# Optimization experiments

Hardware: AMD Instinct MI355X
Metric: run time of the kernel (lower is better)

The kernel has to match this reference:

```python
import jax, jax.numpy as jnp
from jax import lax
import numpy as np

D_MODEL = 1024
BATCH = 4
SEQ = 4096
DEPTH = 4

GRID_W = 64
EPS = 1e-6
NA_HEADS = 8
NA_HEAD_DIM = 64
NA_WIN_R = 8
NA_WIN_C = 16
NA_QCOLS = 16
NA_KCOLS = 2 * NA_WIN_C
GLA_HEADS = 4
GLA_DK = 64
GLA_DV = 128
GLA_GATE_RANK = 16
GLA_GATE_TAU = 16.0
GLA_CHUNK = 64
MLA_HEADS = 4
MLA_Q_RANK = 256
MLA_KV_RANK = 256
MLA_NOPE = 128
MLA_ROPE = 64
MLA_V = 128
MLA_QBLOCK = 128
ROPE_THETA = 10000.0
D_FF = 2816
N_BRANCH = 3
NA_W = NA_HEADS * NA_HEAD_DIM
GLA_QK_W = GLA_HEADS * GLA_DK
GLA_V_W = GLA_HEADS * GLA_DV
MLA_QK_HEAD = MLA_NOPE + MLA_ROPE
MLA_V_W = MLA_HEADS * MLA_V
IN_SPLITS = (NA_W, NA_W, NA_W,
             GLA_QK_W, GLA_QK_W, GLA_V_W, GLA_V_W, GLA_GATE_RANK, GLA_GATE_RANK,
             MLA_Q_RANK, MLA_KV_RANK, MLA_ROPE,
             N_BRANCH * D_MODEL)
D_IN = 6752


def rms_norm(x, g):
    xf = x.astype(jnp.float32)
    y = xf * lax.rsqrt(jnp.mean(xf * xf, axis=-1, keepdims=True) + EPS)
    return (y * g.astype(jnp.float32)).astype(x.dtype)


def swiglu(h, w1, w3, w2):
    return (jax.nn.silu(h @ w1) * (h @ w3)) @ w2


def split_cols(z, sizes):
    out, start = [], 0
    for n in sizes:
        out.append(z[..., start:start + n])
        start += n
    return out


def neighborhood_attention(q, k, v, rpb):
    B, S, H, d = q.shape
    rows = S // GRID_W
    win_r = min(NA_WIN_R, rows)
    nj = GRID_W // NA_QCOLS
    r = np.arange(rows)
    r0 = np.clip(r - win_r // 2, 0, rows - win_r)
    ridx = r0[:, None] + np.arange(win_r)
    j = np.arange(nj)
    k0 = np.clip(j * NA_QCOLS - NA_WIN_C // 2, 0, GRID_W - NA_KCOLS)
    cidx = k0[:, None] + np.arange(NA_KCOLS)
    qc = j[:, None] * NA_QCOLS + np.arange(NA_QCOLS)
    c0 = np.clip(qc - NA_WIN_C // 2, 0, GRID_W - NA_WIN_C)
    col_ok = (cidx[:, None, :] >= c0[..., None]) & (cidx[:, None, :] < c0[..., None] + NA_WIN_C)
    mask = np.broadcast_to(col_ok[:, :, None, :], (nj, NA_QCOLS, win_r, NA_KCOLS)).reshape(nj, NA_QCOLS, win_r * NA_KCOLS)
    dr = ridx - r[:, None] + (NA_WIN_R - 1)
    dc = np.clip(cidx[:, None, :] - qc[:, :, None] + (NA_WIN_C - 1), 0, 2 * NA_WIN_C - 2)
    bias = rpb[:, dr[:, None, None, :, None], dc[None, :, :, None, :]]
    bias = bias.reshape(H, rows, nj, NA_QCOLS, win_r * NA_KCOLS)

    ri = ridx[:, None, :, None]
    ci = cidx[None, :, None, :]
    kg = k.reshape(B, rows, GRID_W, H, d)[:, ri, ci].reshape(B, rows, nj, win_r * NA_KCOLS, H, d)
    vg = v.reshape(B, rows, GRID_W, H, d)[:, ri, ci].reshape(B, rows, nj, win_r * NA_KCOLS, H, d)
    qg = q.reshape(B, rows, nj, NA_QCOLS, H, d)
    s = jnp.einsum('brjqhd,brjkhd->bhrjqk', qg, kg).astype(jnp.float32) * (d ** -0.5)
    s = jnp.where(mask, s + bias.astype(jnp.float32), -1e30)
    p = jax.nn.softmax(s, axis=-1).astype(v.dtype)
    o = jnp.einsum('bhrjqk,brjkhd->brjqhd', p, vg)
    return o.reshape(B, S, H * d)


def gla_chunked(q, k, v, g, strict):
    B, H, S, dk = q.shape
    dv = v.shape[-1]
    n = S // GLA_CHUNK
    q = q.reshape(B, H, n, GLA_CHUNK, dk)
    k = k.reshape(B, H, n, GLA_CHUNK, dk)
    g = g.reshape(B, H, n, GLA_CHUNK, dk)
    v = v.reshape(B, H, n, GLA_CHUNK, dv)
    b = jnp.cumsum(g, axis=3)
    b_last = b[:, :, :, -1:, :]
    qe = q * jnp.exp(b)
    ke = k * jnp.exp(-b)
    k_end = k * jnp.exp(b_last - b)
    tri = np.tril(np.ones((GLA_CHUNK, GLA_CHUNK), dtype=bool), -1 if strict else 0)
    a = jnp.where(tri, jnp.einsum('bhnid,bhnjd->bhnij', qe, ke), 0.0)
    o_intra = jnp.einsum('bhnij,bhnjv->bhniv', a, v)
    upd = jnp.einsum('bhncd,bhncv->bhndv', k_end, v)
    decay = jnp.exp(b_last[:, :, :, 0, :])

    def step(state, inp):
        dec, u = inp
        return dec[..., None] * state + u, state

    init = jnp.zeros((B, H, dk, dv), q.dtype)
    _, s_prev = lax.scan(step, init, (jnp.moveaxis(decay, 2, 0), jnp.moveaxis(upd, 2, 0)))
    s_prev = jnp.moveaxis(s_prev, 0, 2)
    o = o_intra + jnp.einsum('bhnid,bhndv->bhniv', qe, s_prev)
    return o.reshape(B, H, S, dv)


def gla_bidirectional(q, k, v, g_fwd, g_bwd):
    t = lambda a: jnp.swapaxes(a.astype(jnp.float32), 1, 2)
    q, k, v, g_fwd, g_bwd = t(q), t(k), t(v), t(g_fwd), t(g_bwd)
    q = q * (GLA_DK ** -0.5)
    flip = lambda a: a[:, :, ::-1]
    o_f = gla_chunked(q, k, v, g_fwd, False)
    o_b = flip(gla_chunked(flip(q), flip(k), flip(v), flip(g_bwd), True))
    return jnp.swapaxes(o_f + o_b, 1, 2)


def rope_tables(S):
    half = MLA_ROPE // 2
    inv = ROPE_THETA ** (-jnp.arange(half, dtype=jnp.float32) / half)
    ang = jnp.arange(S, dtype=jnp.float32)[:, None] * inv[None, :]
    return jnp.cos(ang), jnp.sin(ang)


def apply_rope(x, cos, sin):
    xf = x.astype(jnp.float32)
    x1, x2 = xf[..., :MLA_ROPE // 2], xf[..., MLA_ROPE // 2:]
    c, s = cos[None, :, None, :], sin[None, :, None, :]
    return jnp.concatenate([x1 * c - x2 * s, x1 * s + x2 * c], axis=-1).astype(x.dtype)


def blocked_softmax_attention(q, k, v, scale):
    B, S, H, dq = q.shape
    nb = S // MLA_QBLOCK
    qb = jnp.moveaxis(q.reshape(B, nb, MLA_QBLOCK, H, dq), 1, 0)

    def one(qblk):
        s = jnp.einsum('bqhd,bkhd->bhqk', qblk, k).astype(jnp.float32) * scale
        p = jax.nn.softmax(s, axis=-1).astype(v.dtype)
        return jnp.einsum('bhqk,bkhd->bqhd', p, v)

    o = lax.map(one, qb)
    return jnp.moveaxis(o, 0, 1).reshape(B, S, H * v.shape[-1])


def mla_attention(c_q, c_kv, k_rope, cq_norm, ckv_norm, w_uq, w_ukv, q_norm, k_norm, cos, sin):
    B, S, _ = c_q.shape
    q = (rms_norm(c_q, cq_norm) @ w_uq).reshape(B, S, MLA_HEADS, MLA_QK_HEAD)
    kv = (rms_norm(c_kv, ckv_norm) @ w_ukv).reshape(B, S, MLA_HEADS, MLA_NOPE + MLA_V)
    k_nope, v = kv[..., :MLA_NOPE], kv[..., MLA_NOPE:]
    k_r = jnp.broadcast_to(k_rope[:, :, None, :], (B, S, MLA_HEADS, MLA_ROPE))
    k = jnp.concatenate([k_nope, k_r], axis=-1)
    q = rms_norm(q, q_norm)
    k = rms_norm(k, k_norm)
    q = jnp.concatenate([q[..., :MLA_NOPE], apply_rope(q[..., MLA_NOPE:], cos, sin)], axis=-1)
    k = jnp.concatenate([k[..., :MLA_NOPE], apply_rope(k[..., MLA_NOPE:], cos, sin)], axis=-1)
    return blocked_softmax_attention(q, k, v, MLA_QK_HEAD ** -0.5)


def setup_inputs(seed: int = 0) -> dict:
    key = jax.random.key(seed)
    ks = iter(jax.random.split(key, 32))
    L = DEPTH
    f32 = jnp.float32

    def w(shape, fan_in):
        return jax.random.normal(next(ks), shape, f32) * (fan_in ** -0.5)

    def gain(shape):
        return 1.0 + 0.05 * jax.random.normal(next(ks), shape, f32)

    def small(shape, scale, offset=0.0):
        return offset + scale * jax.random.normal(next(ks), shape, f32)

    return {
        "x": jax.random.normal(next(ks), (BATCH, SEQ, D_MODEL), f32),
        "ffn1_norm": gain((L, D_MODEL)),
        "ffn1_w1": w((L, D_MODEL, D_FF), D_MODEL),
        "ffn1_w3": w((L, D_MODEL, D_FF), D_MODEL),
        "ffn1_w2": w((L, D_FF, D_MODEL), D_FF),
        "mix_norm": gain((L, D_MODEL)),
        "w_in": w((L, D_MODEL, D_IN), D_MODEL),
        "na_q_norm": gain((L, NA_HEAD_DIM)),
        "na_k_norm": gain((L, NA_HEAD_DIM)),
        "na_rpb": small((L, NA_HEADS, 2 * NA_WIN_R - 1, 2 * NA_WIN_C - 1), 0.1),
        "gla_gf_up": w((L, GLA_GATE_RANK, GLA_QK_W), GLA_GATE_RANK),
        "gla_gf_bias": small((L, GLA_QK_W), 0.1, 2.0),
        "gla_gb_up": w((L, GLA_GATE_RANK, GLA_QK_W), GLA_GATE_RANK),
        "gla_gb_bias": small((L, GLA_QK_W), 0.1, 2.0),
        "gla_out_norm": gain((L, GLA_DV)),
        "mla_cq_norm": gain((L, MLA_Q_RANK)),
        "mla_ckv_norm": gain((L, MLA_KV_RANK)),
        "mla_w_uq": w((L, MLA_Q_RANK, MLA_HEADS * MLA_QK_HEAD), MLA_Q_RANK),
        "mla_w_ukv": w((L, MLA_KV_RANK, MLA_HEADS * (MLA_NOPE + MLA_V)), MLA_KV_RANK),
        "mla_q_norm": gain((L, MLA_QK_HEAD)),
        "mla_k_norm": gain((L, MLA_QK_HEAD)),
        "w_br_na": w((L, NA_W, D_MODEL), NA_W),
        "w_br_gla": w((L, GLA_V_W, D_MODEL), GLA_V_W),
        "w_br_mla": w((L, MLA_V_W, D_MODEL), MLA_V_W),
        "w_out": w((L, D_MODEL, D_MODEL), D_MODEL),
        "ffn2_norm": gain((L, D_MODEL)),
        "ffn2_w1": w((L, D_MODEL, D_FF), D_MODEL),
        "ffn2_w3": w((L, D_MODEL, D_FF), D_MODEL),
        "ffn2_w2": w((L, D_FF, D_MODEL), D_FF),
    }


def reference(x, ffn1_norm, ffn1_w1, ffn1_w3, ffn1_w2, mix_norm, w_in,
              na_q_norm, na_k_norm, na_rpb,
              gla_gf_up, gla_gf_bias, gla_gb_up, gla_gb_bias, gla_out_norm,
              mla_cq_norm, mla_ckv_norm, mla_w_uq, mla_w_ukv, mla_q_norm, mla_k_norm,
              w_br_na, w_br_gla, w_br_mla, w_out,
              ffn2_norm, ffn2_w1, ffn2_w3, ffn2_w2):
    B, S, D = x.shape
    cos, sin = rope_tables(S)
    for l in range(DEPTH):
        x = x + 0.5 * swiglu(rms_norm(x, ffn1_norm[l]), ffn1_w1[l], ffn1_w3[l], ffn1_w2[l])

        h = rms_norm(x, mix_norm[l])
        z = h @ w_in[l]
        (na_q, na_k, na_v, gq, gk, gv, gr, gfl, gbl, c_q, c_kv, k_rope, gates) = split_cols(z, IN_SPLITS)

        qa = rms_norm(na_q.reshape(B, S, NA_HEADS, NA_HEAD_DIM), na_q_norm[l])
        ka = rms_norm(na_k.reshape(B, S, NA_HEADS, NA_HEAD_DIM), na_k_norm[l])
        va = na_v.reshape(B, S, NA_HEADS, NA_HEAD_DIM)
        y_na = neighborhood_attention(qa, ka, va, na_rpb[l])

        g_f = jax.nn.log_sigmoid((gfl @ gla_gf_up[l] + gla_gf_bias[l]).astype(jnp.float32)) / GLA_GATE_TAU
        g_b = jax.nn.log_sigmoid((gbl @ gla_gb_up[l] + gla_gb_bias[l]).astype(jnp.float32)) / GLA_GATE_TAU
        o_gla = gla_bidirectional(gq.reshape(B, S, GLA_HEADS, GLA_DK), gk.reshape(B, S, GLA_HEADS, GLA_DK),
                                  gv.reshape(B, S, GLA_HEADS, GLA_DV),
                                  g_f.reshape(B, S, GLA_HEADS, GLA_DK), g_b.reshape(B, S, GLA_HEADS, GLA_DK))
        o_gla = rms_norm(o_gla, gla_out_norm[l]).astype(x.dtype).reshape(B, S, GLA_V_W)
        y_gla = o_gla * jax.nn.silu(gr)

        y_mla = mla_attention(c_q, c_kv, k_rope, mla_cq_norm[l], mla_ckv_norm[l], mla_w_uq[l], mla_w_ukv[l],
                              mla_q_norm[l], mla_k_norm[l], cos, sin)

        gt = jax.nn.sigmoid(gates.reshape(B, S, N_BRANCH, D))
        mixed = (gt[:, :, 0] * (y_na @ w_br_na[l])
                 + gt[:, :, 1] * (y_gla @ w_br_gla[l])
                 + gt[:, :, 2] * (y_mla @ w_br_mla[l]))
        x = x + mixed @ w_out[l]

        x = x + 0.5 * swiglu(rms_norm(x, ffn2_norm[l]), ffn2_w1[l], ffn2_w3[l], ffn2_w2[l])
    return x
```

## Files before the change

kernel.hip:

```cpp
#include <hip/hip_runtime.h>
#include <hip/hip_cooperative_groups.h>
#include <cstdio>
#include <cstdint>
namespace cg = cooperative_groups;

namespace pg8 {
#define PG8_LAS __attribute__((address_space(3)))
typedef unsigned short bf16_t;
typedef short bf16x8 __attribute__((ext_vector_type(8)));
typedef float f32x4 __attribute__((ext_vector_type(4)));
typedef unsigned u32x4 __attribute__((ext_vector_type(4)));
typedef unsigned u32x2 __attribute__((ext_vector_type(2)));
constexpr int BM = 256, BK = 64, HALF = 128, HTB = HALF * BK * 2  , STAGE_BYTES = 8 * HTB, NXCD = 8, WGM = 8;

__host__ __device__ __forceinline__ int lds_byte(int r, int c) { const int st = (r >> 4) * 2 + (c >> 5), rr = r & 15, cc = c & 31, ob = rr * 64 + cc * 2; return st * 1024 + (ob ^ (((ob >> 9) & 1) << 5)); }
__host__ __device__ __forceinline__ void stage_rc(int b, int& R, int& C) { const int st = b / 1024, sb = b % 1024, swz = sb ^ (((sb >> 9) & 1) << 5); R = (st >> 1) * 16 + swz / 64; C = (st & 1) * 32 + (swz % 64) / 2; }
__host__ __device__ __forceinline__ int perm32(int rho) { const int n = rho >> 4, i = rho & 15; return 8 * (i >> 2) + 4 * n + (i & 3); }

struct Unit { int pm, pn; };
struct Gemm { const bf16_t* A; const bf16_t* Bt; int M, N, K, lda, ldb; };

struct StaticOrder {
    int nM, nN, nwg, G, c;
    __host__ __device__ void init(int M, int N, int G_, int c_) { nM = M / BM; nN = N / BM; nwg = nM * nN; G = G_; c = c_; }
// ... 203 lines not shown
#undef PG8_SA
#undef PG8_SB
#undef PG8_STAGE
#undef PG8_LDA
#undef PG8_LDB
#undef PG8_MMA
#undef PG8_WAIT_V
#undef PG8_WAIT_L
#undef PG8_BAR
#undef PG8_SCHED
}
}

#define LAS __attribute__((address_space(3)))
typedef unsigned short bf16;
typedef unsigned v4u __attribute__((ext_vector_type(4)));
typedef unsigned v2u __attribute__((ext_vector_type(2)));
typedef float f32x4 __attribute__((ext_vector_type(4)));
typedef float f32x16 __attribute__((ext_vector_type(16)));
typedef short bf16x8 __attribute__((ext_vector_type(8)));
typedef short s16x4 __attribute__((ext_vector_type(4)));
typedef short v4i16_t __attribute__((ext_vector_type(4)));

constexpr int NWAVES = 8, NTHR = 512;
constexpr int M = 16384, DM = 1024, FF = 2816, DIN = 6752, ZP = 6912, SEQ = 4096, DEPTH = 4;
constexpr float EPS = 1e-6f, LOG2E = 1.4426950408889634f;
constexpr int ZQ_NA = 0, ZK_NA = 512, ZV_NA = 1024, ZGQ = 1536, ZGK = 1792, ZGV = 2048, ZGR = 2560, ZGFL = 3072, ZGBL = 3088, ZCQ = 3104, ZCKV = 3360, ZKR = 3616, ZGATE = 3680;
constexpr size_t MiB = 1u << 20;
constexpr size_t WS_WT = 1 * MiB, WS_XN = 57 * MiB, WS_Z = 89 * MiB, WS_QR = 305 * MiB, WS_KVR = 329 * MiB, WS_KF = 361 * MiB, WS_U = 385 * MiB, WS_DD = 449 * MiB, WS_END = 450 * MiB;
constexpr size_t WT_13A = 0, WT_2A = 11534336, WT_IN = 17301504, WT_UQ = 31457280, WT_UKV = 31850496, WT_BR = 32374784, WT_OUT = 35520512, WT_13B = 37617664, WT_2B = 49152000;
constexpr int LDS_BYTES = 135168;

struct Args { const float* in[29]; float* out; unsigned char* ws; };

#define LDS_WAIT() asm volatile("s_waitcnt lgkmcnt(0)" ::: "memory")
__device__ __forceinline__ unsigned pk2(float lo, float hi) { return pg8::cvt_pk_bf16(lo, hi); }
__device__ __forceinline__ float bf2f(bf16 h) { return __builtin_bit_cast(float, (unsigned)h << 16); }
__device__ __forceinline__ bf16 f2bf(float f) { return (bf16)(pk2(f, 0.f) & 0xffffu); }
__device__ __forceinline__ float wave_sum(float v) {
#pragma unroll
    for (int o = 1; o < 64; o <<= 1) v += __shfl_xor(v, o);
    return v;
}
__device__ __forceinline__ int opaque_tid() { int t = threadIdx.x; asm volatile("" : "+v"(t)); return t; }
__device__ __forceinline__ int crow(int r, int hi) { return (r & 3) + 8 * (r >> 2) + 4 * hi; }
__device__ __forceinline__ s16x4 vtr(const LAS char* p) { return __builtin_bit_cast(s16x4, __builtin_amdgcn_ds_read_tr16_b64_v4i16((LAS v4i16_t*)p)); }
__device__ __forceinline__ bf16x8 tr_frag(const LAS char* p0, const LAS char* p1) { const s16x4 a = vtr(p0), b = vtr(p1); return (bf16x8){a[0], a[1], a[2], a[3], b[0], b[1], b[2], b[3]}; }
__device__ __forceinline__ bf16x8 pack8(float a0, float a1, float a2, float a3, float a4, float a5, float a6, float a7) {
    v4u w; w.x = pk2(a0, a1); w.y = pk2(a2, a3); w.z = pk2(a4, a5); w.w = pk2(a6, a7); return __builtin_bit_cast(bf16x8, w);
}
#define MFMA32(a, b, c) __builtin_amdgcn_mfma_f32_32x32x16_bf16((a), (b), (c), 0, 0, 0)
#define MFMA16(a, b, c) __builtin_amdgcn_mfma_f32_16x16x32_bf16((a), (b), (c), 0, 0, 0)

__device__ __forceinline__ void tr_item(const float* __restrict__ W, int K, int N, bf16* WT, int k0, int n0, int drow0, LAS float* scr, int lane) {
#pragma unroll 8
    for (int i = 0; i < 32; ++i) { const int kk = 2 * i + (lane >> 5); scr[kk * 33 + (lane & 31)] = W[(size_t)(k0 + kk) * N + n0 + (lane & 31)]; }
    LDS_WAIT();
    const int c = lane & 7;
#pragma unroll
    for (int j = 0; j < 4; ++j) { const int n = (lane >> 3) + 8 * j; const LAS float* s = scr + (8 * c) * 33 + n;
        v4u o; o.x = pk2(s[0 * 33], s[1 * 33]); o.y = pk2(s[2 * 33], s[3 * 33]); o.z = pk2(s[4 * 33], s[5 * 33]); o.w = pk2(s[6 * 33], s[7 * 33]);
        *(v4u*)(WT + (size_t)(drow0 + n) * K + k0 + 8 * c) = o; }
    LDS_WAIT();
}
struct MatDesc { const float* W; bf16* WT; int K, N, mode, roff; };
__device__ __forceinline__ MatDesc mat_desc(int idx, int l, const Args& a, unsigned char* wt) {
    MatDesc d; d.mode = 0; d.roff = 0;
    switch (idx) {
    case 0:  d.W = a.in[2] + (size_t)l * DM * FF;  d.WT = (bf16*)(wt + WT_13A); d.K = DM; d.N = FF; d.mode = 1; d.roff = 0; break;
    case 1:  d.W = a.in[3] + (size_t)l * DM * FF;  d.WT = (bf16*)(wt + WT_13A); d.K = DM; d.N = FF; d.mode = 1; d.roff = 1; break;
    case 2:  d.W = a.in[4] + (size_t)l * FF * DM;  d.WT = (bf16*)(wt + WT_2A);  d.K = FF; d.N = DM; break;
    case 3:  d.W = a.in[6] + (size_t)l * DM * DIN; d.WT = (bf16*)(wt + WT_IN);  d.K = DM; d.N = DIN; break;
    case 4:  d.W = a.in[17] + (size_t)l * 256 * 768;  d.WT = (bf16*)(wt + WT_UQ);  d.K = 256; d.N = 768; break;
    case 5:  d.W = a.in[18] + (size_t)l * 256 * 1024; d.WT = (bf16*)(wt + WT_UKV); d.K = 256; d.N = 1024; break;
    case 6:  d.W = a.in[21] + (size_t)l * 512 * 1024; d.WT = (bf16*)(wt + WT_BR);  d.K = 512; d.N = 1024; d.roff = 0; break;
    case 7:  d.W = a.in[22] + (size_t)l * 512 * 1024; d.WT = (bf16*)(wt + WT_BR);  d.K = 512; d.N = 1024; d.roff = 1024; break;
    case 8:  d.W = a.in[23] + (size_t)l * 512 * 1024; d.WT = (bf16*)(wt + WT_BR);  d.K = 512; d.N = 1024; d.roff = 2048; break;
    case 9:  d.W = a.in[24] + (size_t)l * DM * DM;  d.WT = (bf16*)(wt + WT_OUT); d.K = DM; d.N = DM; break;
    case 10: d.W = a.in[26] + (size_t)l * DM * FF;  d.WT = (bf16*)(wt + WT_13B); d.K = DM; d.N = FF; d.mode = 1; d.roff = 0; break;
    case 11: d.W = a.in[27] + (size_t)l * DM * FF;  d.WT = (bf16*)(wt + WT_13B); d.K = DM; d.N = FF; d.mode = 1; d.roff = 1; break;
    default: d.W = a.in[28] + (size_t)l * FF * DM;  d.WT = (bf16*)(wt + WT_2B);  d.K = FF; d.N = DM; break;
    }
    return d;
}
__device__ __forceinline__ void convert_phase(const Args& a, int l, LAS unsigned char* lds) {
    const int tid = opaque_tid(), lane = tid & 63, wave = __builtin_amdgcn_readfirstlane(tid >> 6), gw = blockIdx.x * NWAVES + wave, NGW = gridDim.x * NWAVES, gtid = blockIdx.x * NTHR + tid, gthreads = gridDim.x * NTHR;
    unsigned char* wt = a.ws + WS_WT;
    LAS float* scr = (LAS float*)(lds + wave * 8704);
    int it = gw;
    for (int mi = 0; mi < 13; ++mi) {
        const MatDesc d = mat_desc(mi, l, a, wt);
        const int nblk = d.N / 32, cnt = (d.K / 64) * nblk;
        for (; it < cnt; it += NGW) {
            const int kb = it / nblk, nb = it - kb * nblk, n0 = 32 * nb;
            const int drow0 = d.mode ? (256 * (n0 >> 7) + 128 * d.roff + (n0 & 127)) : (d.roff + n0);
            tr_item(d.W, d.K, d.N, d.WT, 64 * kb, n0, drow0, scr, lane);
        }
        it -= cnt;
    }
    v4u* pad = (v4u*)(wt + WT_IN + (size_t)DIN * DM * 2);
    const int npad = (ZP - DIN) * DM * 2 / 16;
    for (int i = gtid; i < npad; i += gthreads) pad[i] = (v4u){0u, 0u, 0u, 0u};
}
__device__ __forceinline__ void norm_phase(const float* x, const float* g, bf16* XN) {
    const int tid = opaque_tid(), lane = tid & 63, wave = __builtin_amdgcn_readfirstlane(tid >> 6), gw = blockIdx.x * NWAVES + wave, NGW = gridDim.x * NWAVES;
    f32x4 gg[4];
// ... 122 lines not shown
        const f32x4 v = *(const f32x4*)(U + ((size_t)(dir * 16 + bh) * 64 + c) * 8192 + dk * 128 + 4 * c4);
        v2u w; w.x = pk2(v.x, v.y); w.y = pk2(v.z, v.w); *(LAS v2u*)(lds + GL_S + dir * 18432 + dk * 288 + c4 * 8) = w; }
    __syncthreads();
    f32x16 oacc = {};
    const int ti = wave >> 2, dvt = wave & 3;
#pragma unroll
    for (int dir = 0; dir < 2; ++dir) {
        const int qo = dir ? GL_QB : GL_QF;
#pragma unroll
        for (int s = 0; s < 4; ++s) {
            const bf16x8 A1 = *(const LAS bf16x8*)(lds + GL_A + dir * 9216 + (32 * ti + r32) * GP + (16 * s + 8 * hi) * 2);
            const LAS char* vp = lds + GL_V + (16 * s + 8 * hi + (i16 >> 2)) * 288 + (32 * dvt + 16 * blk + 4 * (i16 & 3)) * 2;
            oacc = MFMA32(A1, tr_frag(vp, vp + 4 * 288), oacc);
            const bf16x8 A2 = *(const LAS bf16x8*)(lds + qo + (32 * ti + r32) * GP + (16 * s + 8 * hi) * 2);
            const LAS char* sp = lds + GL_S + dir * 18432 + (16 * s + 8 * hi + (i16 >> 2)) * 288 + (32 * dvt + 16 * blk + 4 * (i16 & 3)) * 2;
            oacc = MFMA32(A2, tr_frag(sp, sp + 4 * 288), oacc); } }
    __syncthreads();
#pragma unroll
    for (int r = 0; r < 16; ++r) *(LAS float*)(lds + GL_O + ((32 * ti + crow(r, hi)) * 132 + 32 * dvt + r32) * 4) = oacc[r];
    __syncthreads();
    { const int row = tid >> 3, seg = tid & 7; float v[16]; float ss = 0.f;
#pragma unroll
      for (int q4 = 0; q4 < 4; ++q4) { const f32x4 t = *(const LAS f32x4*)(lds + GL_O + (row * 132 + 16 * seg + 4 * q4) * 4); v[4 * q4] = t.x; v[4 * q4 + 1] = t.y; v[4 * q4 + 2] = t.z; v[4 * q4 + 3] = t.w; }
#pragma unroll
      for (int q = 0; q < 16; ++q) ss += v[q] * v[q];
      ss += __shfl_xor(ss, 1); ss += __shfl_xor(ss, 2); ss += __shfl_xor(ss, 4);
      const float rr = 1.0f / sqrtf(ss * (1.0f / 128.0f) + EPS);
      bf16* zr = Z + (tok0 + row) * ZP;
      const v4u g0 = *(const v4u*)(zr + ZGR + 128 * h + 16 * seg), g1 = *(const v4u*)(zr + ZGR + 128 * h + 16 * seg + 8);
      const unsigned gw_[8] = {g0.x, g0.y, g0.z, g0.w, g1.x, g1.y, g1.z, g1.w};
      const float* gn = a.in[14] + l * 128 + 16 * seg;
      unsigned ow[8];
#pragma unroll
      for (int q = 0; q < 8; ++q) { const float ga = pg8::bflo(gw_[q]), gb = pg8::bfhi(gw_[q]);
          const float ya = (v[2 * q] * rr * gn[2 * q]) * (ga * pg8::fsigmoid(ga)), yb = (v[2 * q + 1] * rr * gn[2 * q + 1]) * (gb * pg8::fsigmoid(gb));
          ow[q] = pk2(ya, yb); }
      *(v4u*)(zr + ZGV + 128 * h + 16 * seg) = (v4u){ow[0], ow[1], ow[2], ow[3]}; *(v4u*)(zr + ZGV + 128 * h + 16 * seg + 8) = (v4u){ow[4], ow[5], ow[6], ow[7]}; }
    __syncthreads();
}
__device__ __forceinline__ void gla_scan_phase(float* U, const float* Dd) {
    const int gtid = blockIdx.x * NTHR + opaque_tid(), gthreads = gridDim.x * NTHR;
    for (int ch = gtid; ch < 2 * 16 * 8192; ch += gthreads) {
        const int e = ch & 8191, dirbh = ch >> 13, dir = dirbh >> 4, dk = e >> 7;
        float* Ub = U + (size_t)dirbh * 64 * 8192 + e; const float* Db = Dd + (size_t)dirbh * 64 * 64 + dk;
        float st = 0.f;
        for (int cc = 0; cc < 64; cc += 8) { float u[8], d[8];
#pragma unroll
            for (int k = 0; k < 8; ++k) { const int c = dir ? 63 - (cc + k) : cc + k; u[k] = Ub[(size_t)c * 8192]; d[k] = Db[c * 64]; }
#pragma unroll
            for (int k = 0; k < 8; ++k) { const int c = dir ? 63 - (cc + k) : cc + k; Ub[(size_t)c * 8192] = st; st = d[k] * st + u[k]; } }
    }
}

__device__ __forceinline__ void na_phase(const Args& a, int l, bf16* Z, LAS unsigned char* lds_u) {
    const int tid = opaque_tid(), lane = tid & 63, wave = __builtin_amdgcn_readfirstlane(tid >> 6), gw = blockIdx.x * NWAVES + wave, NGW = gridDim.x * NWAVES;
    LAS char* wv = (LAS char*)lds_u + wave * 16384;
    const int l15 = lane & 15, quad = lane >> 4;
    for (int it = gw; it < 8192; it += NGW) {
        const int j = it & 3, r = (it >> 2) & 63, h = (it >> 8) & 7, b = it >> 11;
        const int r0 = min(max(r - 4, 0), 56), k0 = min(max(16 * j - 8, 0), 32);
        const size_t tq = (size_t)b * SEQ + r * 64 + 16 * j + l15;
        const bf16* qp = Z + tq * ZP + ZQ_NA + 64 * h + 8 * quad;
        const bf16x8 qf0 = *(const bf16x8*)qp, qf1 = *(const bf16x8*)(qp + 32);
        f32x4 s[16];
#pragma unroll
        for (int kt = 0; kt < 16; ++kt) { const size_t tk = (size_t)b * SEQ + (r0 + (kt >> 1)) * 64 + k0 + 16 * (kt & 1) + l15;
            const bf16* kp = Z + tk * ZP + ZK_NA + 64 * h + 8 * quad;
            const bf16x8 kf0 = *(const bf16x8*)kp, kf1 = *(const bf16x8*)(kp + 32);
            f32x4 acc = {0.f, 0.f, 0.f, 0.f}; acc = MFMA16(kf0, qf0, acc); acc = MFMA16(kf1, qf1, acc); s[kt] = acc; if ((kt & 3) == 3) asm volatile("" ::: "memory"); }
        const int qc = 16 * j + l15, c0 = min(max(qc - 8, 0), 48);
        const float* rp = a.in[9] + (size_t)((l * 8 + h) * 15) * 31;
        float mx = -1e30f;
#pragma unroll
        for (int kt = 0; kt < 16; ++kt)
#pragma unroll
            for (int i = 0; i < 4; ++i) { const int kc = k0 + 16 * (kt & 1) + 4 * quad + i, kr = r0 + (kt >> 1), dr = kr - r + 7, dc = min(max(kc - qc + 15, 0), 30);
                const bool ok = (kc >= c0) && (kc < c0 + 16);
                const float v = ok ? s[kt][i] + rp[dr * 31 + dc] * LOG2E : -1e30f; s[kt][i] = v; mx = fmaxf(mx, v); }
        mx = fmaxf(mx, __shfl_xor(mx, 16)); mx = fmaxf(mx, __shfl_xor(mx, 32));
        float lsum = 0.f;
#pragma unroll
        for (int kt = 0; kt < 16; ++kt)
#pragma unroll
            for (int i = 0; i < 4; ++i) { const float p = __builtin_amdgcn_exp2f(s[kt][i] - mx); s[kt][i] = p; lsum += p; }
        lsum += __shfl_xor(lsum, 16); lsum += __shfl_xor(lsum, 32);
        const float inv = 1.0f / lsum;
        f32x4 o[4];
#pragma unroll
        for (int c = 0; c < 4; ++c) o[c] = (f32x4){0.f, 0.f, 0.f, 0.f};
#pragma unroll
        for (int half = 0; half < 2; ++half) {
            LDS_WAIT();
#pragma unroll
            for (int i = 0; i < 16; ++i) { const int id = lane + 64 * i, tl = id >> 3, ch = id & 7;
                const size_t tk = (size_t)b * SEQ + (r0 + 4 * half + (tl >> 5)) * 64 + k0 + (tl & 31);
                *(LAS v4u*)(wv + tl * 128 + ch * 16) = *(const v4u*)(Z + tk * ZP + ZV_NA + 64 * h + 8 * ch); }
            LDS_WAIT();
#pragma unroll
            for (int s4 = 0; s4 < 4; ++s4) { const int sw = 4 * half + s4;
                const bf16x8 pf = pack8(s[2 * sw][0], s[2 * sw][1], s[2 * sw][2], s[2 * sw][3], s[2 * sw + 1][0], s[2 * sw + 1][1], s[2 * sw + 1][2], s[2 * sw + 1][3]);
#pragma unroll
                for (int c = 0; c < 4; ++c) { const LAS char* vp = wv + (32 * s4 + 4 * quad + (l15 >> 2)) * 128 + (16 * c + 4 * (l15 & 3)) * 2;
                    o[c] = MFMA16(tr_frag(vp, vp + 16 * 128), pf, o[c]); } }
        }
        bf16* op = Z + tq * ZP + ZQ_NA + 64 * h + 4 * quad;
#pragma unroll
        for (int c = 0; c < 4; ++c) { v2u w; w.x = pk2(o[c][0] * inv, o[c][1] * inv); w.y = pk2(o[c][2] * inv, o[c][3] * inv); *(v2u*)(op + 16 * c) = w; }
    }
    LDS_WAIT();
}

__device__ __forceinline__ void mla_prep_phase(const Args& a, int l, const bf16* Z, bf16* QR, const bf16* KVR, bf16* KF) {
    const int tid = opaque_tid(), lane = tid & 63, wave = __builtin_amdgcn_readfirstlane(tid >> 6), gw = blockIdx.x * NWAVES + wave, NGW = gridDim.x * NWAVES;
    const float* qn = a.in[19] + l * 192; const float* kn = a.in[20] + l * 192;
    const float gq0 = qn[2 * lane], gq1 = qn[2 * lane + 1], gq2 = qn[128 + lane];
    const float gk0 = kn[2 * lane], gk1 = kn[2 * lane + 1], gk2 = kn[128 + lane];
    const float inv_freq = exp2f(-(float)(lane & 31) * (13.287712379549449f / 32.0f));
    const float qs = 0.07216878364870322f * LOG2E;
    for (int m = gw; m < M; m += NGW) {
        const int pos = m & (SEQ - 1);
        float sn, cs; sincosf((float)pos * inv_freq, &sn, &cs);
        const float krp = bf2f(Z[(size_t)m * ZP + ZKR + lane]);
#pragma unroll
        for (int h = 0; h < 4; ++h) {
            { bf16* qp = QR + (size_t)m * 768 + 192 * h;
              const unsigned w = *(const unsigned*)(qp + 2 * lane); const float n0 = pg8::bflo(w), n1 = pg8::bfhi(w), rp = bf2f(qp[128 + lane]);
              const float r = 1.0f / sqrtf(wave_sum(n0 * n0 + n1 * n1 + rp * rp) * (1.0f / 192.0f) + EPS);
              const float x = rp * r * gq2, y = __shfl_xor(x, 32);
              const float ro = (lane < 32) ? (x * cs - y * sn) : (y * sn + x * cs);
              *(unsigned*)(qp + 2 * lane) = pk2(n0 * r * gq0 * qs, n1 * r * gq1 * qs); qp[128 + lane] = f2bf(ro * qs); }
            { const bf16* kp = KVR + (size_t)m * 1024 + 256 * h; bf16* ko = KF + (size_t)m * 768 + 192 * h;
              const unsigned w = *(const unsigned*)(kp + 2 * lane); const float n0 = pg8::bflo(w), n1 = pg8::bfhi(w), rp = krp;
              const float r = 1.0f / sqrtf(wave_sum(n0 * n0 + n1 * n1 + rp * rp) * (1.0f / 192.0f) + EPS);
              const float x = rp * r * gk2, y = __shfl_xor(x, 32);
              const float ro = (lane < 32) ? (x * cs - y * sn) : (y * sn + x * cs);
              *(unsigned*)(ko + 2 * lane) = pk2(n0 * r * gk0, n1 * r * gk1); ko[128 + lane] = f2bf(ro); }
        }
    }
}

constexpr int MK_P = 400, MV_P = 288, MK_BYTES = 64 * MK_P, MSTG = MK_BYTES + 64 * MV_P;
__device__ __forceinline__ void mla_attn_unit(LAS unsigned char* lds_u, const bf16* QF, const bf16* KF, const bf16* KVR, bf16* Z, int b, int h, int qb) {
    LAS char* lds = (LAS char*)lds_u;
    const int tid = opaque_tid(), lane = tid & 63, wave = __builtin_amdgcn_readfirstlane(tid >> 6), r32 = lane & 31, hi = lane >> 5, i16 = lane & 15, blk = (lane >> 4) & 1;
    const size_t tokb = (size_t)b * SEQ;
    const size_t qtok = tokb + 256 * qb + 32 * wave + r32;
    bf16x8 qf[12];
    { const bf16* qp = QF + qtok * 768 + 192 * h + 8 * hi;
#pragma unroll
      for (int s = 0; s < 12; ++s) qf[s] = *(const bf16x8*)(qp + 16 * s); }
    f32x16 o[4];
#pragma unroll
    for (int c = 0; c < 4; ++c) o[c] = f32x16{};
    float mrun = -1e30f, lrun = 0.f;
    int krow[3], kch[3];
#pragma unroll
    for (int i = 0; i < 3; ++i) { const int id = tid + NTHR * i; krow[i] = id / 24; kch[i] = id - krow[i] * 24; }
    const bf16* kbase = KF + tokb * 768 + 192 * h; const bf16* vbase = KVR + tokb * 1024 + 256 * h + 128;
    v4u kreg[3], vreg[2];
#define MLA_LOAD(t) do { _Pragma("unroll") for (int i = 0; i < 3; ++i) kreg[i] = *(const v4u*)(kbase + (size_t)(64 * (t) + krow[i]) * 768 + 8 * kch[i]); \
        _Pragma("unroll") for (int i = 0; i < 2; ++i) { const int id = tid + NTHR * i; vreg[i] = *(const v4u*)(vbase + (size_t)(64 * (t) + (id >> 4)) * 1024 + 8 * (id & 15)); } } while (0)
#define MLA_STORE(buf) do { _Pragma("unroll") for (int i = 0; i < 3; ++i) *(LAS v4u*)(lds + (buf) * MSTG + krow[i] * MK_P + kch[i] * 16) = kreg[i]; \
        _Pragma("unroll") for (int i = 0; i < 2; ++i) { const int id = tid + NTHR * i; *(LAS v4u*)(lds + (buf) * MSTG + MK_BYTES + (id >> 4) * MV_P + (id & 15) * 16) = vreg[i]; } } while (0)
    MLA_LOAD(0); MLA_STORE(0);
    __syncthreads();
    for (int t = 0; t < 64; ++t) {
        const int cur = t & 1;
        if (t + 1 < 64) MLA_LOAD(t + 1);
        const LAS char* kb = lds + cur * MSTG; const LAS char* vb = kb + MK_BYTES;
        f32x16 p0 = f32x16{}, p1 = f32x16{};
#pragma unroll
        for (int s = 0; s < 12; ++s) {
            const bf16x8 k0 = *(const LAS bf16x8*)(kb + r32 * MK_P + (16 * s + 8 * hi) * 2);
            const bf16x8 k1 = *(const LAS bf16x8*)(kb + (32 + r32) * MK_P + (16 * s + 8 * hi) * 2);
            p0 = MFMA32(k0, qf[s], p0); p1 = MFMA32(k1, qf[s], p1); }
        float mx = fmaxf(p0[0], p1[0]);
#pragma unroll
        for (int r = 1; r < 16; ++r) mx = fmaxf(mx, fmaxf(p0[r], p1[r]));
        mx = fmaxf(mx, __shfl_xor(mx, 32));
        const float mn = fmaxf(mrun, mx), f = __builtin_amdgcn_exp2f(mrun - mn); mrun = mn; lrun *= f;
#pragma unroll
        for (int c = 0; c < 4; ++c)
#pragma unroll
            for (int r = 0; r < 16; ++r) o[c][r] *= f;
        float ls = 0.f;
#pragma unroll
        for (int r = 0; r < 16; ++r) { p0[r] = __builtin_amdgcn_exp2f(p0[r] - mn); p1[r] = __builtin_amdgcn_exp2f(p1[r] - mn); ls += p0[r] + p1[r]; }
        lrun += ls;
        bf16x8 pf[4];
        pf[0] = pack8(p0[0], p0[1], p0[2], p0[3], p0[4], p0[5], p0[6], p0[7]); pf[1] = pack8(p0[8], p0[9], p0[10], p0[11], p0[12], p0[13], p0[14], p0[15]);
        pf[2] = pack8(p1[0], p1[1], p1[2], p1[3], p1[4], p1[5], p1[6], p1[7]); pf[3] = pack8(p1[8], p1[9], p1[10], p1[11], p1[12], p1[13], p1[14], p1[15]);
#pragma unroll
        for (int c = 0; c < 4; ++c)
#pragma unroll
            for (int s = 0; s < 4; ++s) { const LAS char* vp = vb + (16 * s + 4 * hi + (i16 >> 2)) * MV_P + (32 * c + 16 * blk + 4 * (i16 & 3)) * 2;
                o[c] = MFMA32(tr_frag(vp, vp + 8 * MV_P), pf[s], o[c]); }
        if (t + 1 < 64) MLA_STORE(cur ^ 1);
        __syncthreads();
    }
#undef MLA_LOAD
#undef MLA_STORE
    lrun += __shfl_xor(lrun, 32);
    const float inv = 1.0f / lrun;
    bf16* op = Z + qtok * ZP + ZCQ + 128 * h + 4 * hi;
#pragma unroll
    for (int c = 0; c < 4; ++c)
#pragma unroll
        for (int g4 = 0; g4 < 4; ++g4) { v2u w; w.x = pk2(o[c][4 * g4] * inv, o[c][4 * g4 + 1] * inv); w.y = pk2(o[c][4 * g4 + 2] * inv, o[c][4 * g4 + 3] * inv);
            *(v2u*)(op + 32 * c + 8 * g4) = w; }
}

#ifndef PH_MASK
#define PH_MASK 0xFFFF
#endif
__global__ void __launch_bounds__(NTHR, 2) mega_fwd(Args a) {
    extern __shared__ __attribute__((aligned(16))) unsigned char lds_raw[];
    LAS unsigned char* lds = (LAS unsigned char*)lds_raw;
    cg::grid_group grid = cg::this_grid();
    const int G = gridDim.x, bx = blockIdx.x;
    const int vcu = (G % 8 == 0) ? (bx % 8) * (G / 8) + bx / 8 : bx;
    unsigned char* ws = a.ws;
    bf16* XN = (bf16*)(ws + WS_XN); bf16* Z = (bf16*)(ws + WS_Z); bf16* Hb = (bf16*)(ws + WS_Z);
    bf16* QR = (bf16*)(ws + WS_QR); bf16* KVR = (bf16*)(ws + WS_KVR); bf16* KF = (bf16*)(ws + WS_KF);
    float* U = (float*)(ws + WS_U); float* MIXF = (float*)(ws + WS_U); float* Dd = (float*)(ws + WS_DD);
    unsigned char* wt = ws + WS_WT;
    float* out = a.out;
    for (int l = 0; l < DEPTH; ++l) {
        const float* xin = (l == 0) ? a.in[0] : out;
#if (PH_MASK >> 0) & 1
        convert_phase(a, l, lds);
        norm_phase(xin, a.in[1] + l * DM, XN);
#endif
        grid.sync();
#if (PH_MASK >> 1) & 1
        { pg8::Gemm g{XN, (const bf16*)(wt + WT_13A), M, 2 * FF, DM, DM, DM}; pg8::StaticOrder S; S.init(M, 2 * FF, G, bx);
          pg8::EpiSwiGLU E{Hb, FF}; pg8::gemm_phase<pg8::EpiSwiGLU, pg8::StaticOrder, true, true>(lds, g, S, E); }
#endif
        grid.sync();
#if (PH_MASK >> 2) & 1
        { pg8::Gemm g{Hb, (const bf16*)(wt + WT_2A), M, DM, FF, FF, FF}; pg8::StaticOrder S; S.init(M, DM, G, bx);
          pg8::EpiResid E{xin, out, DM, 0.5f}; pg8::gemm_phase<pg8::EpiResid, pg8::StaticOrder, true, true>(lds, g, S, E); }
#endif
        grid.sync();
#if (PH_MASK >> 3) & 1
        norm_phase(out, a.in[5] + l * DM, XN);
#endif
        grid.sync();
#if (PH_MASK >> 4) & 1
        { pg8::Gemm g{XN, (const bf16*)(wt + WT_IN), M, ZP, DM, DM, DM}; pg8::StaticOrder S; S.init(M, ZP, G, bx);
          pg8::EpiBf16 E{Z, ZP}; pg8::gemm_phase<pg8::EpiBf16, pg8::StaticOrder, true, true>(lds, g, S, E); }
#endif
        grid.sync();
#if (PH_MASK >> 5) & 1
        token_prep_phase(a, l, Z);
        for (int it = bx; it < 1024; it += G) gla_item(a, l, 0, it >> 8, (it >> 6) & 3, it & 63, Z, U, Dd, lds);
#endif
        grid.sync();
#if (PH_MASK >> 6) & 1
        { pg8::Gemm g{Z + ZCQ, (const bf16*)(wt + WT_UQ), M, 768, 256, ZP, 256}; pg8::StaticOrder S; S.init(M, 768, G, bx);
          pg8::EpiBf16 E{QR, 768}; pg8::gemm_phase<pg8::EpiBf16, pg8::StaticOrder, true, true>(lds, g, S, E); }
        __syncthreads();
        { pg8::Gemm g{Z + ZCKV, (const bf16*)(wt + WT_UKV), M, 1024, 256, ZP, 256}; pg8::StaticOrder S; S.init(M, 1024, G, bx);
          pg8::EpiBf16 E{KVR, 1024}; pg8::gemm_phase<pg8::EpiBf16, pg8::StaticOrder, true, true>(lds, g, S, E); }
        __syncthreads();
        gla_scan_phase(U, Dd);
        na_phase(a, l, Z, lds);
#endif
        grid.sync();
#if (PH_MASK >> 7) & 1
        mla_prep_phase(a, l, Z, QR, KVR, KF);
        __syncthreads();
        for (int it = bx; it < 1024; it += G) gla_item(a, l, 1, it >> 8, (it >> 6) & 3, it & 63, Z, U, Dd, lds);
#endif
        grid.sync();
#if (PH_MASK >> 8) & 1
        for (int u = vcu; u < 256; u += G) { mla_attn_unit(lds, QR, KF, KVR, Z, (u >> 4) >> 2, (u >> 4) & 3, u & 15); __syncthreads(); }
#endif
        grid.sync();
#if (PH_MASK >> 9) & 1
        { pg8::Gemm g{Z, (const bf16*)(wt + WT_BR), M, 1024, 512, ZP, 512}; pg8::MergeOrder S{G, bx, ZQ_NA, ZGV, ZCQ};
          pg8::EpiMerge E{Z, ZP, ZGATE, MIXF, XN}; pg8::gemm_phase<pg8::EpiMerge, pg8::MergeOrder, true, true>(lds, g, S, E); }
#endif
        grid.sync();
#if (PH_MASK >> 10) & 1
        { pg8::Gemm g{XN, (const bf16*)(wt + WT_OUT), M, DM, DM, DM, DM}; pg8::StaticOrder S; S.init(M, DM, G, bx);
          pg8::EpiResid E{out, out, DM, 1.0f}; pg8::gemm_phase<pg8::EpiResid, pg8::StaticOrder, true, true>(lds, g, S, E); }
#endif
        grid.sync();
#if (PH_MASK >> 11) & 1
        norm_phase(out, a.in[25] + l * DM, XN);
#endif
        grid.sync();
#if (PH_MASK >> 12) & 1
        { pg8::Gemm g{XN, (const bf16*)(wt + WT_13B), M, 2 * FF, DM, DM, DM}; pg8::StaticOrder S; S.init(M, 2 * FF, G, bx);
          pg8::EpiSwiGLU E{Hb, FF}; pg8::gemm_phase<pg8::EpiSwiGLU, pg8::StaticOrder, true, true>(lds, g, S, E); }
#endif
        grid.sync();
#if (PH_MASK >> 13) & 1
        { pg8::Gemm g{Hb, (const bf16*)(wt + WT_2B), M, DM, FF, FF, FF}; pg8::StaticOrder S; S.init(M, DM, G, bx);
          pg8::EpiResid E{out, out, DM, 0.5f}; pg8::gemm_phase<pg8::EpiResid, pg8::StaticOrder, true, true>(lds, g, S, E); }
#endif
        grid.sync();
    }
}

extern "C" void kernel_launch(void* const* d_in, const int* in_sizes, int n_in, void* d_out, int out_size, void* d_ws, size_t ws_size, hipStream_t stream) {
    static int grid = 0;
    if (grid == 0) {
        if (n_in != 29 || out_size != M * DM || ws_size < WS_END) { fprintf(stderr, "kernel_launch: unexpected shapes / workspace (%d inputs, out %d, ws %zu)\n", n_in, out_size, ws_size); grid = -1; return; }
        int dev = 0, cus = 0, per_cu = 0;
        (void)hipGetDevice(&dev); (void)hipDeviceGetAttribute(&cus, hipDeviceAttributeMultiprocessorCount, dev);
        (void)hipFuncSetAttribute((const void*)mega_fwd, hipFuncAttributeMaxDynamicSharedMemorySize, LDS_BYTES);
        if (hipOccupancyMaxActiveBlocksPerMultiprocessor(&per_cu, (const void*)mega_fwd, NTHR, LDS_BYTES) != hipSuccess || per_cu < 1) per_cu = 1;
        (void)hipGetLastError();
        grid = cus * per_cu; if (grid > 256) grid = 256;
        if (grid <= 0) grid = 256;
    }
    if (grid < 0) return;
    Args a{};
    for (int i = 0; i < 29; ++i) a.in[i] = (const float*)d_in[i];
    a.out = (float*)d_out; a.ws = (unsigned char*)d_ws;
    void* args[] = {&a};
    hipError_t e = hipLaunchCooperativeKernel((const void*)mega_fwd, dim3(grid), dim3(NTHR), args, LDS_BYTES, stream);
    if (e != hipSuccess) fprintf(stderr, "cooperative launch failed: %s (grid %d)\n", hipGetErrorString(e), grid);
}
```

Measured before the change: 7.789 ms.

## Replace cooperative grid.sync with a hierarchical per-XCD atomic barrier

Every grid-wide sync between phases of the persistent megakernel becomes a two-level barrier. Blocks first arrive on a counter for their own XCD (read from a hardware register). The last arrival per XCD then joins a top-level counter, and release fans back out through per-XCD generation words. This cuts cross-die atomic traffic and the spin cost of the cooperative-groups barrier. In exchange it needs a memset of the workspace head on every launch and a spin-timeout escape that could weaken correctness if it ever fires. Compile-time DUP_MASK hooks that duplicate phases for profiling are also added, but they are off by default.

```diff
diff --git a/kernel.hip b/kernel.hip
--- a/kernel.hip
+++ b/kernel.hip
@@ -279,6 +279,74 @@
 #define MFMA32(a, b, c) __builtin_amdgcn_mfma_f32_32x32x16_bf16((a), (b), (c), 0, 0, 0)
 #define MFMA16(a, b, c) __builtin_amdgcn_mfma_f32_16x16x32_bf16((a), (b), (c), 0, 0, 0)
 
+#define XB_TMO      128
+#define XB_XCNT(j)  (256  + 64 * (j))
+#define XB_XSUB(j)  (1280 + 64 * (j))
+#define XB_XGEN(j)  (2304 + 64 * (j))
+#define XB_TOP      3328
+#define XB_TOPGEN   3392
+#define XCD_BAR_WORDS 3456
+#define XB_SPIN_CAP (1u << 18)
+
+__device__ __forceinline__ unsigned xb_ld(unsigned* p)              { return __hip_atomic_load(p, __ATOMIC_RELAXED, __HIP_MEMORY_SCOPE_AGENT); }
+__device__ __forceinline__ unsigned xb_add(unsigned* p, unsigned v) { return __hip_atomic_fetch_add(p, v, __ATOMIC_RELAXED, __HIP_MEMORY_SCOPE_AGENT); }
+__device__ __forceinline__ unsigned xb_xcc_id() { return (unsigned)__builtin_amdgcn_s_getreg((3 << 11) | 20) & 0xFu; }
+#define XB_SPIN(cond, bar) do { unsigned _sp = 0; while (cond) { __builtin_amdgcn_s_sleep(1); \
+    if ((++_sp & 255u) == 0u) { if (xb_ld(&(bar)[XB_TMO])) break; if (_sp > XB_SPIN_CAP) { atomicAdd(&(bar)[XB_TMO], 1u); break; } } } } while (0)
+
+struct XcdBarrier {
+    unsigned* bar; unsigned x;
+    volatile LAS unsigned* st;
+};
+
+__device__ __forceinline__ XcdBarrier xcd_barrier_post(unsigned* bar, volatile LAS unsigned* st) {
+    XcdBarrier b; b.bar = bar; b.x = xb_xcc_id(); b.st = st;
+    if (threadIdx.x == 0) (void)xb_add(&bar[XB_XCNT(b.x)], 1u);
+    return b;
+}
+__device__ __forceinline__ void xcd_barrier_complete(unsigned* bar, unsigned x, unsigned& nloc, unsigned& nx) {
+    const unsigned G = gridDim.x * gridDim.y * gridDim.z;
+    unsigned sum, cnt, mine, sp = 0u;
+    for (;;) {
+        sum = 0u; cnt = 0u; mine = 0u;
+#pragma unroll
+        for (unsigned j = 0; j < 16; ++j) { const unsigned c = xb_ld(&bar[XB_XCNT(j)]); sum += c; cnt += (c > 0u) ? 1u : 0u; mine = (j == x) ? c : mine; }
+        if (sum == G) break;
+        __builtin_amdgcn_s_sleep(1);
+        if ((++sp & 255u) == 0u) { if (xb_ld(&bar[XB_TMO])) break; if (sp > XB_SPIN_CAP) { atomicAdd(&bar[XB_TMO], 1u); break; } }
+    }
+    nloc = mine > 0u ? mine : 1u; nx = cnt > 0u ? cnt : 1u;
+}
+
+__device__ __forceinline__ void xcd_barrier(const XcdBarrier& b) {
+    asm volatile("s_waitcnt vmcnt(0)" ::: "memory");
+    __syncthreads();
+    if (threadIdx.x == 0) {
+        unsigned* bar = b.bar;
+        __builtin_amdgcn_s_waitcnt(0);
+        unsigned nloc = b.st[0], nx = b.st[1];
+        if (nloc == 0u) { xcd_barrier_complete(bar, b.x, nloc, nx); b.st[0] = nloc; b.st[1] = nx; }
+        const unsigned old = xb_add(&bar[XB_XSUB(b.x)], 1u);
+        const unsigned gen = old / nloc;
+        if (old + 1u == (gen + 1u) * nloc) {
+            __builtin_amdgcn_fence(__ATOMIC_RELEASE, "agent");
+            asm volatile("s_waitcnt vmcnt(0)" ::: "memory");
+            const unsigned og = xb_add(&bar[XB_TOP], 1u);
+            const unsigned tg = og / nx;
+            if (og + 1u == (tg + 1u) * nx) xb_add(&bar[XB_TOPGEN], 1u);
+            else XB_SPIN(xb_ld(&bar[XB_TOPGEN]) == tg, bar);
+            __builtin_amdgcn_fence(__ATOMIC_ACQUIRE, "agent");
+            xb_add(&bar[XB_XGEN(b.x)], 1u);
+            asm volatile("s_waitcnt vmcnt(0)" ::: "memory");
+        } else {
+            XB_SPIN(xb_ld(&bar[XB_XGEN(b.x)]) == gen, bar);
+            __builtin_amdgcn_fence(__ATOMIC_ACQUIRE, "agent");
+            asm volatile("s_waitcnt vmcnt(0)" ::: "memory");
+        }
+    }
+    __syncthreads();
+}
+
 __device__ __forceinline__ void tr_item(const float* __restrict__ W, int K, int N, bf16* WT, int k0, int n0, int drow0, LAS float* scr, int lane) {
 #pragma unroll 8
     for (int i = 0; i < 32; ++i) { const int kk = 2 * i + (lane >> 5); scr[kk * 33 + (lane & 31)] = W[(size_t)(k0 + kk) * N + n0 + (lane & 31)]; }
@@ -507,7 +575,7 @@
     }
 }
 
-__device__ __forceinline__ void na_phase(const Args& a, int l, bf16* Z, LAS unsigned char* lds_u) {
+__device__ __forceinline__ void na_phase(const Args& a, int l, bf16* Z, LAS unsigned char* lds_u, bf16* O, int OP) {
     const int tid = opaque_tid(), lane = tid & 63, wave = __builtin_amdgcn_readfirstlane(tid >> 6), gw = blockIdx.x * NWAVES + wave, NGW = gridDim.x * NWAVES;
     LAS char* wv = (LAS char*)lds_u + wave * 16384;
     const int l15 = lane & 15, quad = lane >> 4;
@@ -558,7 +626,7 @@
                 for (int c = 0; c < 4; ++c) { const LAS char* vp = wv + (32 * s4 + 4 * quad + (l15 >> 2)) * 128 + (16 * c + 4 * (l15 & 3)) * 2;
                     o[c] = MFMA16(tr_frag(vp, vp + 16 * 128), pf, o[c]); } }
         }
-        bf16* op = Z + tq * ZP + ZQ_NA + 64 * h + 4 * quad;
+        bf16* op = O + tq * OP + 64 * h + 4 * quad;
 #pragma unroll
         for (int c = 0; c < 4; ++c) { v2u w; w.x = pk2(o[c][0] * inv, o[c][1] * inv); w.y = pk2(o[c][2] * inv, o[c][3] * inv); *(v2u*)(op + 16 * c) = w; }
     }
@@ -665,13 +733,25 @@
             *(v2u*)(op + 32 * c + 8 * g4) = w; }
 }
 
+#ifndef DUP_MASK
+#define DUP_MASK 0
+#endif
 #ifndef PH_MASK
 #define PH_MASK 0xFFFF
+#endif
+#if DUP_MASK & 8
+#define GSYNC() do { xcd_barrier(xbar); xcd_barrier(xbar); } while (0)
+#else
+#define GSYNC() xcd_barrier(xbar)
 #endif
 __global__ void __launch_bounds__(NTHR, 2) mega_fwd(Args a) {
     extern __shared__ __attribute__((aligned(16))) unsigned char lds_raw[];
     LAS unsigned char* lds = (LAS unsigned char*)lds_raw;
     cg::grid_group grid = cg::this_grid();
+    if (threadIdx.x < 2) ((volatile LAS unsigned*)(lds + 131072))[threadIdx.x] = 0u;
+    __syncthreads();
+    const XcdBarrier xbar = xcd_barrier_post((unsigned*)a.ws, (volatile LAS unsigned*)(lds + 131072));
+    grid.sync();
     const int G = gridDim.x, bx = blockIdx.x;
     const int vcu = (G % 8 == 0) ? (bx % 8) * (G / 8) + bx / 8 : bx;
     unsigned char* ws = a.ws;
@@ -686,31 +766,35 @@
         convert_phase(a, l, lds);
         norm_phase(xin, a.in[1] + l * DM, XN);
 #endif
-        grid.sync();
+        GSYNC();
 #if (PH_MASK >> 1) & 1
         { pg8::Gemm g{XN, (const bf16*)(wt + WT_13A), M, 2 * FF, DM, DM, DM}; pg8::StaticOrder S; S.init(M, 2 * FF, G, bx);
-          pg8::EpiSwiGLU E{Hb, FF}; pg8::gemm_phase<pg8::EpiSwiGLU, pg8::StaticOrder, true, true>(lds, g, S, E); }
-#endif
-        grid.sync();
+          pg8::EpiSwiGLU E{Hb, FF}; pg8::gemm_phase<pg8::EpiSwiGLU, pg8::StaticOrder, true, true>(lds, g, S, E);
+#if DUP_MASK & 1
+          __syncthreads(); pg8::gemm_phase<pg8::EpiSwiGLU, pg8::StaticOrder, true, true>(lds, g, S, E);
+#endif
+        }
+#endif
+        GSYNC();
 #if (PH_MASK >> 2) & 1
         { pg8::Gemm g{Hb, (const bf16*)(wt + WT_2A), M, DM, FF, FF, FF}; pg8::StaticOrder S; S.init(M, DM, G, bx);
           pg8::EpiResid E{xin, out, DM, 0.5f}; pg8::gemm_phase<pg8::EpiResid, pg8::StaticOrder, true, true>(lds, g, S, E); }
 #endif
-        grid.sync();
+        GSYNC();
 #if (PH_MASK >> 3) & 1
         norm_phase(out, a.in[5] + l * DM, XN);
 #endif
-        grid.sync();
+        GSYNC();
 #if (PH_MASK >> 4) & 1
         { pg8::Gemm g{XN, (const bf16*)(wt + WT_IN), M, ZP, DM, DM, DM}; pg8::StaticOrder S; S.init(M, ZP, G, bx);
           pg8::EpiBf16 E{Z, ZP}; pg8::gemm_phase<pg8::EpiBf16, pg8::StaticOrder, true, true>(lds, g, S, E); }
 #endif
-        grid.sync();
+        GSYNC();
 #if (PH_MASK >> 5) & 1
         token_prep_phase(a, l, Z);
         for (int it = bx; it < 1024; it += G) gla_item(a, l, 0, it >> 8, (it >> 6) & 3, it & 63, Z, U, Dd, lds);
 #endif
-        grid.sync();
+        GSYNC();
 #if (PH_MASK >> 6) & 1
         { pg8::Gemm g{Z + ZCQ, (const bf16*)(wt + WT_UQ), M, 768, 256, ZP, 256}; pg8::StaticOrder S; S.init(M, 768, G, bx);
           pg8::EpiBf16 E{QR, 768}; pg8::gemm_phase<pg8::EpiBf16, pg8::StaticOrder, true, true>(lds, g, S, E); }
@@ -719,43 +803,53 @@
           pg8::EpiBf16 E{KVR, 1024}; pg8::gemm_phase<pg8::EpiBf16, pg8::StaticOrder, true, true>(lds, g, S, E); }
         __syncthreads();
         gla_scan_phase(U, Dd);
-        na_phase(a, l, Z, lds);
-#endif
-        grid.sync();
+#if DUP_MASK & 4
+        na_phase(a, l, Z, lds, (bf16*)(ws + 450 * MiB), 512);
+#endif
+        na_phase(a, l, Z, lds, Z + ZQ_NA, ZP);
+#endif
+        GSYNC();
 #if (PH_MASK >> 7) & 1
         mla_prep_phase(a, l, Z, QR, KVR, KF);
         __syncthreads();
         for (int it = bx; it < 1024; it += G) gla_item(a, l, 1, it >> 8, (it >> 6) & 3, it & 63, Z, U, Dd, lds);
 #endif
-        grid.sync();
+        GSYNC();
 #if (PH_MASK >> 8) & 1
         for (int u = vcu; u < 256; u += G) { mla_attn_unit(lds, QR, KF, KVR, Z, (u >> 4) >> 2, (u >> 4) & 3, u & 15); __syncthreads(); }
-#endif
-        grid.sync();
+#if DUP_MASK & 2
+        for (int u = vcu; u < 256; u += G) { mla_attn_unit(lds, QR, KF, KVR, Z, (u >> 4) >> 2, (u >> 4) & 3, u & 15); __syncthreads(); }
+#endif
+#endif
+        GSYNC();
 #if (PH_MASK >> 9) & 1
         { pg8::Gemm g{Z, (const bf16*)(wt + WT_BR), M, 1024, 512, ZP, 512}; pg8::MergeOrder S{G, bx, ZQ_NA, ZGV, ZCQ};
           pg8::EpiMerge E{Z, ZP, ZGATE, MIXF, XN}; pg8::gemm_phase<pg8::EpiMerge, pg8::MergeOrder, true, true>(lds, g, S, E); }
 #endif
-        grid.sync();
+        GSYNC();
 #if (PH_MASK >> 10) & 1
         { pg8::Gemm g{XN, (const bf16*)(wt + WT_OUT), M, DM, DM, DM, DM}; pg8::StaticOrder S; S.init(M, DM, G, bx);
           pg8::EpiResid E{out, out, DM, 1.0f}; pg8::gemm_phase<pg8::EpiResid, pg8::StaticOrder, true, true>(lds, g, S, E); }
 #endif
-        grid.sync();
+        GSYNC();
 #if (PH_MASK >> 11) & 1
         norm_phase(out, a.in[25] + l * DM, XN);
 #endif
-        grid.sync();
+        GSYNC();
 #if (PH_MASK >> 12) & 1
         { pg8::Gemm g{XN, (const bf16*)(wt + WT_13B), M, 2 * FF, DM, DM, DM}; pg8::StaticOrder S; S.init(M, 2 * FF, G, bx);
-          pg8::EpiSwiGLU E{Hb, FF}; pg8::gemm_phase<pg8::EpiSwiGLU, pg8::StaticOrder, true, true>(lds, g, S, E); }
-#endif
-        grid.sync();
+          pg8::EpiSwiGLU E{Hb, FF}; pg8::gemm_phase<pg8::EpiSwiGLU, pg8::StaticOrder, true, true>(lds, g, S, E);
+#if DUP_MASK & 1
+          __syncthreads(); pg8::gemm_phase<pg8::EpiSwiGLU, pg8::StaticOrder, true, true>(lds, g, S, E);
+#endif
+        }
+#endif
+        GSYNC();
 #if (PH_MASK >> 13) & 1
         { pg8::Gemm g{Hb, (const bf16*)(wt + WT_2B), M, DM, FF, FF, FF}; pg8::StaticOrder S; S.init(M, DM, G, bx);
           pg8::EpiResid E{out, out, DM, 0.5f}; pg8::gemm_phase<pg8::EpiResid, pg8::StaticOrder, true, true>(lds, g, S, E); }
 #endif
-        grid.sync();
+        GSYNC();
     }
 }
 
@@ -772,6 +866,7 @@
         if (grid <= 0) grid = 256;
     }
     if (grid < 0) return;
+    if (hipMemsetAsync(d_ws, 0, 16384, stream) != hipSuccess) { fprintf(stderr, "kernel_launch: memset failed\n"); return; }
     Args a{};
     for (int i = 0; i < 29; ++i) a.in[i] = (const float*)d_in[i];
     a.out = (float*)d_out; a.ws = (unsigned char*)d_ws;
```

Result: faster. 6.676 ms (-14.3%).
